# Kernel tuning notes

Measured on AMD Instinct MI355X. Metric: run time of the kernel, lower is better.

The kernel has to match this reference:

```python
import jax, jax.numpy as jnp
from jax import lax
import numpy as np

D_MODEL = 1024
BATCH = 8
SEQ = 4096
DEPTH = 2

CTX_LEN = 256
GRID_W = 64
HEAD_DIM = 64
NA_HEADS = 6
NA_KR = 8
NA_KW = 16
NA_QB = 16
NA_SPAN = NA_QB + NA_KW
SWA_HEADS = 6
SWA_KV_HEADS = 2
SWA_WINDOW = 128
SWA_BLOCK = 128
FNET_GROUPS = 4
FNET_GROUP_DIM = 64
NA_WIDTH = NA_HEADS * HEAD_DIM
SWA_WIDTH = SWA_HEADS * HEAD_DIM
SWA_KV_WIDTH = SWA_KV_HEADS * HEAD_DIM
FNET_WIDTH = FNET_GROUPS * FNET_GROUP_DIM
D_MIX = NA_WIDTH + SWA_WIDTH + FNET_WIDTH
D_IN = 3 * NA_WIDTH + SWA_WIDTH + 2 * SWA_KV_WIDTH + FNET_WIDTH
IN_SPLITS = (NA_WIDTH, 2 * NA_WIDTH, 3 * NA_WIDTH, 3 * NA_WIDTH + SWA_WIDTH,
             3 * NA_WIDTH + SWA_WIDTH + SWA_KV_WIDTH, 3 * NA_WIDTH + SWA_WIDTH + 2 * SWA_KV_WIDTH)
D_FF = 256 * ((8 * D_MODEL // 3 + 255) // 256)
N_SUB = 3
N_MOD = 3 * N_SUB
MACARON_WEIGHT = 0.5
ROPE_BASE = 10000.0
RMS_EPS = 1e-6
NEG_INF = -1e30


def rms_norm(x, g):
    x32 = x.astype(jnp.float32)
    y = x32 * lax.rsqrt(jnp.mean(x32 * x32, axis=-1, keepdims=True) + RMS_EPS)
    return (y * g.astype(jnp.float32)).astype(x.dtype)


def modulate(h, shift, scale):
    return h * (1 + scale) + shift


def swiglu(h, w1, w2):
    gate, up = jnp.split(h @ w1, 2, axis=-1)
    return (jax.nn.silu(gate) * up) @ w2


def rope_half(x, pos):
    half = x.shape[-1] // 2
    inv = ROPE_BASE ** (-jnp.arange(half, dtype=jnp.float32) / half)
    ang = pos[:, None] * inv[None, :]
    cos = jnp.cos(ang)[:, None, :]
    sin = jnp.sin(ang)[:, None, :]
    x1, x2 = x[..., :half], x[..., half:]
    return jnp.concatenate([x1 * cos - x2 * sin, x1 * sin + x2 * cos], axis=-1)


def axial_rope(x):
    s = x.shape[1]
    t = jnp.arange(s)
    rows = (t // GRID_W).astype(jnp.float32)
    cols = (t % GRID_W).astype(jnp.float32)
    x32 = x.astype(jnp.float32)
    a = x.shape[-1] // 2
    out = jnp.concatenate([rope_half(x32[..., :a], rows), rope_half(x32[..., a:], cols)], axis=-1)
    return out.astype(x.dtype)


def _na_column_tables():
    n_jb = GRID_W // NA_QB
    k_start = np.clip(np.arange(n_jb) * NA_QB - NA_KW // 2, 0, GRID_W - NA_SPAN)
    col_idx = k_start[:, None] + np.arange(NA_SPAN)[None, :]
    q_col = np.arange(n_jb)[:, None] * NA_QB + np.arange(NA_QB)[None, :]
    w_start = np.clip(q_col - NA_KW // 2, 0, GRID_W - NA_KW)[..., None]
    k_col = col_idx[:, None, :]
    valid = (k_col >= w_start) & (k_col < w_start + NA_KW)
    offset = np.clip(k_col - q_col[..., None] + NA_KW - 1, 0, 2 * NA_KW - 2)
    return col_idx, valid, offset


def neighbourhood_attention(q, k, v, kc, vc, rpb):
    b, s, h, hd = q.shape
    rows = s // GRID_W
    kr = min(NA_KR, rows)
    n_jb = GRID_W // NA_QB
    n_lat = kr * NA_SPAN
    scale = hd ** -0.5
    col_idx, col_valid, col_off = _na_column_tables()
    qg = q.reshape(b, rows, n_jb, NA_QB, h, hd)
    kg = k.reshape(b, rows, GRID_W, h, hd)[:, :, col_idx]
    vg = v.reshape(b, rows, GRID_W, h, hd)[:, :, col_idx]
    rpb_col = rpb[:, :, col_off]
    valid = jnp.asarray(col_valid)[None, None, :, :, None, :]

    def row_step(r):
        rs = jnp.clip(r - kr // 2, 0, rows - kr)
        q_r = lax.dynamic_index_in_dim(qg, r, axis=1, keepdims=False)
        k_r = lax.dynamic_slice_in_dim(kg, rs, kr, axis=1)
        v_r = lax.dynamic_slice_in_dim(vg, rs, kr, axis=1)
        row_off = rs + jnp.arange(kr) - r + NA_KR - 1
        bias = jnp.transpose(rpb_col[:, row_off], (0, 2, 3, 1, 4)).astype(jnp.float32)
        s_lat = jnp.einsum('bjqhd,bijshd->bhjqis', q_r, k_r).astype(jnp.float32) * scale + bias
        s_lat = jnp.where(valid, s_lat, NEG_INF).reshape(b, h, n_jb, NA_QB, n_lat)
        s_ctx = jnp.einsum('bjqhd,blhd->bhjql', q_r, kc).astype(jnp.float32) * scale
        p = jax.nn.softmax(jnp.concatenate([s_lat, s_ctx], axis=-1), axis=-1).astype(v.dtype)
        p_lat = p[..., :n_lat].reshape(b, h, n_jb, NA_QB, kr, NA_SPAN)
        p_ctx = p[..., n_lat:]
        return (jnp.einsum('bhjqis,bijshd->bjqhd', p_lat, v_r)
                + jnp.einsum('bhjql,blhd->bjqhd', p_ctx, vc))

    out = lax.map(row_step, jnp.arange(rows))
    return jnp.moveaxis(out, 0, 1).reshape(b, s, h * hd)


def window_gqa_attention(q, k, v, kc, vc, sink):
    b, s, h, hd = q.shape
    kvh = k.shape[2]
    g = h // kvh
    n_ctx = kc.shape[1]
    nb = s // SWA_BLOCK
    span = 3 * SWA_BLOCK
    scale = hd ** -0.5
    qb = q.reshape(b, nb, SWA_BLOCK, kvh, g, hd)
    pad = ((0, 0), (SWA_BLOCK, SWA_BLOCK), (0, 0), (0, 0))
    kp = jnp.pad(k, pad)
    vp = jnp.pad(v, pad)
    rel = jnp.arange(span)[None, :] - SWA_BLOCK - jnp.arange(SWA_BLOCK)[:, None]
    in_window = jnp.abs(rel) <= SWA_WINDOW
    sink_l = jnp.broadcast_to(sink.astype(jnp.float32).reshape(1, kvh, g, 1, 1), (b, kvh, g, SWA_BLOCK, 1))

    def block_step(n):
        q_n = lax.dynamic_index_in_dim(qb, n, axis=1, keepdims=False)
        k_n = lax.dynamic_slice_in_dim(kp, n * SWA_BLOCK, span, axis=1)
        v_n = lax.dynamic_slice_in_dim(vp, n * SWA_BLOCK, span, axis=1)
        kpos = (n - 1) * SWA_BLOCK + jnp.arange(span)
        valid = in_window & ((kpos >= 0) & (kpos < s))[None, :]
        s_lat = jnp.einsum('bqkgd,bskd->bkgqs', q_n, k_n).astype(jnp.float32) * scale
        s_lat = jnp.where(valid, s_lat, NEG_INF)
        s_ctx = jnp.einsum('bqkgd,blkd->bkgql', q_n, kc).astype(jnp.float32) * scale
        p = jax.nn.softmax(jnp.concatenate([s_lat, s_ctx, sink_l], axis=-1), axis=-1).astype(v.dtype)
        return (jnp.einsum('bkgqs,bskd->bqkgd', p[..., :span], v_n)
                + jnp.einsum('bkgql,blkd->bqkgd', p[..., span:span + n_ctx], vc))

    out = lax.map(block_step, jnp.arange(nb))
    return jnp.moveaxis(out, 0, 1).reshape(b, s, h * hd)


def context_attention(qc, kc, vc, sink=None):
    b, l, h, hd = qc.shape
    kvh = kc.shape[2]
    g = h // kvh
    q5 = qc.reshape(b, l, kvh, g, hd)
    sc = jnp.einsum('blkgd,bmkd->bkglm', q5, kc).astype(jnp.float32) * hd ** -0.5
    if sink is not None:
        sk = jnp.broadcast_to(sink.astype(jnp.float32).reshape(1, kvh, g, 1, 1), (b, kvh, g, l, 1))
        sc = jnp.concatenate([sc, sk], axis=-1)
    p = jax.nn.softmax(sc, axis=-1)[..., :l].astype(vc.dtype)
    return jnp.einsum('bkglm,bmkd->blkgd', p, vc).reshape(b, l, h * hd)


def fourier_mix(u):
    b, n, _ = u.shape
    u4 = u.astype(jnp.float32).reshape(b, n, FNET_GROUPS, FNET_GROUP_DIM)
    f = jnp.fft.fft2(u4, axes=(1, 3), norm='ortho').real
    return f.reshape(b, n, FNET_WIDTH).astype(u.dtype)


def project_groups(h, w_in):
    b, n, _ = h.shape
    aq, ak, av, bq, bk, bv, fu = jnp.split(h @ w_in, IN_SPLITS, axis=-1)
    heads = lambda t, nh: t.reshape(b, n, nh, HEAD_DIM)
    return (heads(aq, NA_HEADS), heads(ak, NA_HEADS), heads(av, NA_HEADS),
            heads(bq, SWA_HEADS), heads(bk, SWA_KV_HEADS), heads(bv, SWA_KV_HEADS), fu)


def mods_of(m, sub):
    return m[..., 3 * sub, :], m[..., 3 * sub + 1, :], m[..., 3 * sub + 2, :]


def ffn_sublayer(h, m, sub, g_pre, g_post, w1, w2):
    shift, scale, gate = mods_of(m, sub)
    y = swiglu(modulate(rms_norm(h, g_pre[sub]), shift, scale), w1, w2)
    return h + MACARON_WEIGHT * gate * rms_norm(y, g_post[sub])


def hybrid_layer(x, xc, mod, mod_c, g_pre, g_post, w_ffn_in, w_ffn_out, w_in, w_out, na_rpb, swa_sink, ctx_out):
    x = ffn_sublayer(x, mod, 0, g_pre, g_post, w_ffn_in[0], w_ffn_out[0])
    xc = ffn_sublayer(xc, mod_c, 0, g_pre, g_post, w_ffn_in[0], w_ffn_out[0])
    sh, sc, gt = mods_of(mod, 1)
    shc, scc, gtc = mods_of(mod_c, 1)
    h = modulate(rms_norm(x, g_pre[1]), sh, sc)
    hc = modulate(rms_norm(xc, g_pre[1]), shc, scc)
    aq, ak, av, bq, bk, bv, fu = project_groups(h, w_in)
    aqc, akc, avc, bqc, bkc, bvc, fuc = project_groups(hc, w_in)
    bq = axial_rope(bq)
    bk = axial_rope(bk)
    o_a = neighbourhood_attention(aq, ak, av, akc, avc, na_rpb)
    o_b = window_gqa_attention(bq, bk, bv, bkc, bvc, swa_sink)
    o_c = fourier_mix(fu)
    o = jnp.concatenate([o_a, o_b, o_c], axis=-1) @ w_out
    x = x + gt * rms_norm(o, g_post[1])
    x = ffn_sublayer(x, mod, 2, g_pre, g_post, w_ffn_in[1], w_ffn_out[1])
    if ctx_out:
        oc = jnp.concatenate([context_attention(aqc, akc, avc),
                              context_attention(bqc, bkc, bvc, swa_sink),
                              fourier_mix(fuc)], axis=-1) @ w_out
        xc = xc + gtc * rms_norm(oc, g_post[1])
        xc = ffn_sublayer(xc, mod_c, 2, g_pre, g_post, w_ffn_in[1], w_ffn_out[1])
    else:
        xc = None
    return x, xc


def setup_inputs(seed: int = 0) -> dict:
    key = jax.random.key(seed)
    ks = jax.random.split(key, 14)
    nrm = jax.random.normal
    f32 = jnp.float32
    return {
        'x': nrm(ks[0], (BATCH, SEQ, D_MODEL), f32),
        'c': nrm(ks[1], (BATCH, D_MODEL), f32),
        'ctx': nrm(ks[2], (BATCH, CTX_LEN, D_MODEL), f32),
        'c_ctx': nrm(ks[3], (D_MODEL,), f32),
        'w_mod': nrm(ks[4], (DEPTH, D_MODEL, N_MOD * D_MODEL), f32) * (0.5 * D_MODEL ** -0.5),
        'b_mod': nrm(ks[5], (DEPTH, N_MOD * D_MODEL), f32) * 0.01,
        'g_pre': 1.0 + 0.01 * nrm(ks[6], (DEPTH, N_SUB, D_MODEL), f32),
        'g_post': 1.0 + 0.01 * nrm(ks[7], (DEPTH, N_SUB, D_MODEL), f32),
        'w_ffn_in': nrm(ks[8], (DEPTH, 2, D_MODEL, 2 * D_FF), f32) * D_MODEL ** -0.5,
        'w_ffn_out': nrm(ks[9], (DEPTH, 2, D_FF, D_MODEL), f32) * D_FF ** -0.5,
        'w_in': nrm(ks[10], (DEPTH, D_MODEL, D_IN), f32) * D_MODEL ** -0.5,
        'w_out': nrm(ks[11], (DEPTH, D_MIX, D_MODEL), f32) * D_MIX ** -0.5,
        'na_rpb': nrm(ks[12], (DEPTH, NA_HEADS, 2 * NA_KR - 1, 2 * NA_KW - 1), f32) * 0.1,
        'swa_sink': nrm(ks[13], (DEPTH, SWA_HEADS), f32) * 0.5,
    }


def reference(x, c, ctx, c_ctx, w_mod, b_mod, g_pre, g_post, w_ffn_in, w_ffn_out, w_in, w_out, na_rpb, swa_sink):
    b = x.shape[0]
    xc = ctx
    c_act = jax.nn.silu(c)
    cc_act = jax.nn.silu(c_ctx)
    for layer in range(DEPTH):
        mod = (c_act @ w_mod[layer] + b_mod[layer]).reshape(b, 1, N_MOD, D_MODEL)
        mod_c = (cc_act @ w_mod[layer] + b_mod[layer]).reshape(N_MOD, D_MODEL)
        x, xc = hybrid_layer(x, xc, mod, mod_c, g_pre[layer], g_post[layer], w_ffn_in[layer], w_ffn_out[layer],
                             w_in[layer], w_out[layer], na_rpb[layer], swa_sink[layer],
                             ctx_out=(layer < DEPTH - 1))
    return x
```

## Files before the change

kernel.hip:

```cpp
#include <hip/hip_runtime.h>
#include <hip/hip_cooperative_groups.h>
#include <cstdio>
namespace cg = cooperative_groups;

#ifndef PROBE_REP_PH
#define PROBE_REP_PH -1
#endif
#ifndef MK_MULTI
#define MK_MULTI 0
#endif

typedef unsigned short u16;
using bf16x8 = __attribute__((ext_vector_type(8))) short;
using bf16x4 = __attribute__((ext_vector_type(4))) short;
using f32x4  = __attribute__((ext_vector_type(4))) float;
#define DI __device__ __forceinline__

constexpr int D = 1024, NB = 8, SEQ = 4096, CTXL = 256, DFF = 2816, NMOD = 9;
constexpr int NLAT = NB * SEQ;
constexpr int NCTX = NB * CTXL;
constexpr int R = NLAT + NCTX;
constexpr int DIN = 2048, DINX = 2304;
constexpr int NTHREADS = 512;
constexpr float LOG2E = 1.4426950408889634f;
// ... 315 lines not shown
#pragma unroll 4
          for (int c = 0; c < 64; ++c) s += tl[kk * 65 + c] * tw[(m * c) & 63];
          p->wint[(size_t)l * DINX * D + (size_t)(1792 + which * 256 + g * 64 + m) * D + k0 + kk] = f2bf(s);
        } }
      __syncthreads();
    } else if (it < O_DFTC) {
      const int k = (it - O_DFT) & 2047, which = (it - O_DFT) >> 11;
      const int col0 = tid * 8; unsigned w[4];
      for (int e = 0; e < 4; ++e) {
        float v[2];
        for (int q = 0; q < 2; ++q) { const int n = col0 + e * 2 + q; const int j = (k * n) & 4095; const float a = (float)j / 2048.f;
          v[q] = (which ? sinpif(a) : cospif(a)) * (1.f / 512.f); }
        w[e] = pack2(v[0], v[1]);
      }
      uint4 o; o.x = w[0]; o.y = w[1]; o.z = w[2]; o.w = w[3];
      *(uint4*)(p->dft + ((size_t)which * 2048 + k) * 4096 + col0) = o;
    } else if (it < O_GEMV) {
      int k = it - O_DFTC; int col = tid; int n = col & 255; int j = (k * n) & 255; float a = (float)j / 128.f;
      float v = (col < 256) ? cospif(a) * (1.f / 128.f) : -sinpif(a) * (1.f / 128.f);
      p->dftc[k * 512 + col] = f2bf(v);
    } else {
      int i2 = it - O_GEMV; int l = i2 / 144, n0 = (i2 % 144) * 64;
      float* act = tl;
      float* red = tl + 1024 * 12;
      for (int e = tid; e < 9 * 1024; e += NTHREADS) {
        int bb = e >> 10, k = e & 1023; float v = (bb < 8) ? p->c[bb * D + k] : p->c_ctx[k];
        act[k * 12 + bb] = v / (1.f + __expf(-v));
      }
      __syncthreads();
      int col = tid & 63, kg = tid >> 6;
      float a[9]; for (int q = 0; q < 9; ++q) a[q] = 0.f;
      const float* wp = p->w_mod + (size_t)l * D * (NMOD * D) + n0 + col;
#pragma unroll 1
      for (int k0 = kg * 128; k0 < kg * 128 + 128; k0 += 16) {
        float wv[16];
        _Pragma("unroll") for (int j = 0; j < 16; ++j) wv[j] = wp[(size_t)(k0 + j) * (NMOD * D)];
        _Pragma("unroll") for (int j = 0; j < 16; ++j) {
          const int k = k0 + j; const float w = wv[j];
          f32x4 a0 = *(const f32x4*)(act + k * 12), a1 = *(const f32x4*)(act + k * 12 + 4); float a8 = act[k * 12 + 8];
          a[0] += a0[0] * w; a[1] += a0[1] * w; a[2] += a0[2] * w; a[3] += a0[3] * w;
          a[4] += a1[0] * w; a[5] += a1[1] * w; a[6] += a1[2] * w; a[7] += a1[3] * w; a[8] += a8 * w;
        }
      }
      for (int q = 0; q < 9; ++q) red[(kg * 9 + q) * 64 + col] = a[q];
      __syncthreads();
      for (int e = tid; e < 9 * 64; e += NTHREADS) {
        int q = e >> 6, cc = e & 63; float s = 0.f;
        for (int g = 0; g < 8; ++g) s += red[(g * 9 + q) * 64 + cc];
        p->mod[((size_t)l * 9 + q) * (NMOD * D) + n0 + cc] = s + p->b_mod[(size_t)l * (NMOD * D) + n0 + cc];
      }
      __syncthreads();
    }
  }
}

DI float wave_sum(float v) { for (int o = 32; o > 0; o >>= 1) v += __shfl_xor(v, o); return v; }

template <int RPW>
DI void norm_rows(PPtr p, int row0, int lane, int lp, int sp, int ln, int sn, bool first) {
  {
    const bool lat = row0 < NLAT; const int bidx = lat ? (row0 >> 12) : 8;
    const float* xin; float* xout;
    if (lat) { xout = p->out + (size_t)row0 * D; xin = first ? p->x + (size_t)row0 * D : xout; }
    else     { xout = p->xc + (size_t)(row0 - NLAT) * D; xin = first ? p->ctx + (size_t)(row0 - NLAT) * D : xout; }
    f32x4 xv[RPW][4]; uint2 yw[RPW][4];
    _Pragma("unroll") for (int r = 0; r < RPW; ++r) _Pragma("unroll") for (int i = 0; i < 4; ++i) xv[r][i] = *(const f32x4*)(xin + (size_t)r * D + i * 256 + lane * 4);
    if (sp >= 0) {
      _Pragma("unroll") for (int r = 0; r < RPW; ++r) _Pragma("unroll") for (int i = 0; i < 4; ++i) yw[r][i] = *(const uint2*)(p->y + (size_t)(row0 + r) * D + i * 256 + lane * 4);
      const float wgt = (sp == 1) ? 1.f : 0.5f;
      const float* gate = p->mod + ((size_t)lp * 9 + bidx) * (NMOD * D) + (3 * sp + 2) * D;
      const float* gp = p->g_post + ((size_t)lp * 3 + sp) * D;
      f32x4 gg[4];
      _Pragma("unroll") for (int i = 0; i < 4; ++i) { f32x4 g = *(const f32x4*)(gate + i * 256 + lane * 4), q = *(const f32x4*)(gp + i * 256 + lane * 4); gg[i] = g * q * wgt; }
      _Pragma("unroll") for (int r = 0; r < RPW; ++r) {
        f32x4 yv[4]; float ss = 0.f;
        _Pragma("unroll") for (int i = 0; i < 4; ++i) {
          yv[i][0] = __uint_as_float(yw[r][i].x << 16); yv[i][1] = __uint_as_float(yw[r][i].x & 0xffff0000u);
          yv[i][2] = __uint_as_float(yw[r][i].y << 16); yv[i][3] = __uint_as_float(yw[r][i].y & 0xffff0000u);
          _Pragma("unroll") for (int j = 0; j < 4; ++j) ss += yv[i][j] * yv[i][j];
        }
        ss = wave_sum(ss);
        const float rr = rsqrtf(ss * (1.f / D) + 1e-6f);
        _Pragma("unroll") for (int i = 0; i < 4; ++i) {
          _Pragma("unroll") for (int j = 0; j < 4; ++j) xv[r][i][j] += gg[i][j] * (yv[i][j] * rr);
          *(f32x4*)(xout + (size_t)r * D + i * 256 + lane * 4) = xv[r][i];
        }
      }
    }
    if (sn >= 0) {
      const float* sh = p->mod + ((size_t)ln * 9 + bidx) * (NMOD * D) + (3 * sn) * D;
      const float* sc = sh + D;
      const float* gq = p->g_pre + ((size_t)ln * 3 + sn) * D;
      f32x4 ma[4], mb[4];
      _Pragma("unroll") for (int i = 0; i < 4; ++i) {
        f32x4 a = *(const f32x4*)(sh + i * 256 + lane * 4), bb = *(const f32x4*)(sc + i * 256 + lane * 4), q = *(const f32x4*)(gq + i * 256 + lane * 4);
        ma[i] = q * (1.f + bb); mb[i] = a;
      }
      _Pragma("unroll") for (int r = 0; r < RPW; ++r) {
        float ss = 0.f;
        _Pragma("unroll") for (int i = 0; i < 4; ++i) _Pragma("unroll") for (int j = 0; j < 4; ++j) ss += xv[r][i][j] * xv[r][i][j];
        ss = wave_sum(ss);
        const float rr = rsqrtf(ss * (1.f / D) + 1e-6f);
        _Pragma("unroll") for (int i = 0; i < 4; ++i) {
          f32x4 ov = (xv[r][i] * rr) * ma[i] + mb[i];
          *(uint2*)(p->hn + (size_t)(row0 + r) * D + i * 256 + lane * 4) = pack4(ov);
        }
      }
    }
  }
}

DI void phase_norm(PPtr p, int M, int lp, int sp, int ln, int sn, bool first) {
  const int tid = TID(); const int lane = tid & 63;
  const int gw = blockIdx.x * (NTHREADS / 64) + (tid >> 6), nw = gridDim.x * (NTHREADS / 64);
  const int main_rows = (M / (nw * 4)) * (nw * 4);
#pragma unroll 1
  for (int row0 = gw * 4; row0 < main_rows; row0 += nw * 4) norm_rows<4>(p, row0, lane, lp, sp, ln, sn, first);
#pragma unroll 1
  for (int row0 = main_rows + gw; row0 < M; row0 += nw) norm_rows<1>(p, row0, lane, lp, sp, ln, sn, first);
}

struct AttnSt { f32x4 o[4]; float m, l; };
DI float ex2(float x) { return __builtin_amdgcn_exp2f(x); }
DI f32x4 mfma16(bf16x8 a, bf16x8 b, f32x4 c) { return __builtin_amdgcn_mfma_f32_16x16x32_bf16(a, b, c, 0, 0, 0); }
constexpr int ATT_K_BYTES = 576 * 128;
constexpr int ATT_V_BYTES = 64 * (576 * 2 + 16);
constexpr int ATT_LDS = ATT_K_BYTES + ATT_V_BYTES;

template <int NK>
DI void attn_fill(char* lds, const u16* kg, int ldk, const u16* vg, int ldv, int tid) {
  constexpr int PV = NK * 2 + 16, NCH = NK * 8 / NTHREADS;
  uint4 kr[NCH], vr[NCH];
  _Pragma("unroll") for (int i = 0; i < NCH; ++i) { const int id = tid + i * NTHREADS, key = id >> 3, c = id & 7;
    kr[i] = *(const uint4*)(kg + (size_t)key * ldk + c * 8); }
  _Pragma("unroll") for (int i = 0; i < NCH; ++i) { const int id = tid + i * NTHREADS, dim = id / (NK / 8), cc = id % (NK / 8);
    vr[i] = *(const uint4*)(vg + (size_t)dim * ldv + cc * 8); }
  _Pragma("unroll") for (int i = 0; i < NCH; ++i) { const int id = tid + i * NTHREADS, key = id >> 3, c = id & 7;
    *(uint4*)(lds + key * 128 + ((c ^ (key & 7)) << 4)) = kr[i]; }
  _Pragma("unroll") for (int i = 0; i < NCH; ++i) { const int id = tid + i * NTHREADS, dim = id / (NK / 8), cc = id % (NK / 8);
    *(uint4*)(lds + ATT_K_BYTES + dim * PV + cc * 16) = vr[i]; }
}

DI void lds_qk(const char* lds, int kk0, int kk1, int quad, bf16x8 q0, bf16x8 q1, f32x4& s0, f32x4& s1) {
  const char* r0 = lds + kk0 * 128; const char* r1 = lds + kk1 * 128;
  const bf16x8 k00 = *(const bf16x8*)(r0 + ((quad ^ (kk0 & 7)) << 4)), k01 = *(const bf16x8*)(r0 + (((4 + quad) ^ (kk0 & 7)) << 4));
  const bf16x8 k10 = *(const bf16x8*)(r1 + ((quad ^ (kk1 & 7)) << 4)), k11 = *(const bf16x8*)(r1 + (((4 + quad) ^ (kk1 & 7)) << 4));
  const f32x4 z = {0.f, 0.f, 0.f, 0.f};
  s0 = mfma16(k00, q0, z); s0 = mfma16(k01, q1, s0);
  s1 = mfma16(k10, q0, z); s1 = mfma16(k11, q1, s1);
}
DI void lds_pv(AttnSt& st, f32x4 s0, f32x4 s1, const char* lds, int pv, int fr, int kv0, int kv1) {
  float mx = fmaxf(fmaxf(fmaxf(s0[0], s0[1]), fmaxf(s0[2], s0[3])), fmaxf(fmaxf(s1[0], s1[1]), fmaxf(s1[2], s1[3])));
  mx = fmaxf(mx, __shfl_xor(mx, 16)); mx = fmaxf(mx, __shfl_xor(mx, 32));
  if (__builtin_amdgcn_ballot_w64(mx > st.m + 6.f)) {
    const float mn = fmaxf(st.m, mx), alpha = ex2(st.m - mn);
    st.m = mn; st.l *= alpha;
    _Pragma("unroll") for (int dt = 0; dt < 4; ++dt) st.o[dt] *= alpha;
  }
  const float mn = st.m;
  f32x4 p0, p1; float ls = 0.f;
  _Pragma("unroll") for (int j = 0; j < 4; ++j) { p0[j] = ex2(s0[j] - mn); p1[j] = ex2(s1[j] - mn); ls += p0[j] + p1[j]; }
  st.l += ls;
  union { bf16x8 v; uint2 h[2]; } pf; pf.h[0] = pack4(p0); pf.h[1] = pack4(p1);
  const char* vb = lds + ATT_K_BYTES + fr * pv;
  _Pragma("unroll") for (int dt = 0; dt < 4; ++dt) {
    union { bf16x8 v; uint2 h[2]; } vf;
    vf.h[0] = *(const uint2*)(vb + dt * 16 * pv + kv0 * 2); vf.h[1] = *(const uint2*)(vb + dt * 16 * pv + kv1 * 2);
    st.o[dt] = mfma16(vf.v, pf.v, st.o[dt]);
  }
}

DI void lds_qk2(const char* kA, const char* kB, int koff, bf16x8 q0, bf16x8 q1, f32x4& s0, f32x4& s1) {
  const bf16x8 k00 = *(const bf16x8*)(kA + koff), k01 = *(const bf16x8*)(kB + koff);
  const bf16x8 k10 = *(const bf16x8*)(kA + koff + 2048), k11 = *(const bf16x8*)(kB + koff + 2048);
  const f32x4 z = {0.f, 0.f, 0.f, 0.f};
  s0 = mfma16(k00, q0, z); s0 = mfma16(k01, q1, s0);
  s1 = mfma16(k10, q0, z); s1 = mfma16(k11, q1, s1);
}
template <int PV>
DI void lds_pv2(AttnSt& st, f32x4 s0, f32x4 s1, const char* vB, int voff) {
  float mx = fmaxf(fmaxf(fmaxf(s0[0], s0[1]), fmaxf(s0[2], s0[3])), fmaxf(fmaxf(s1[0], s1[1]), fmaxf(s1[2], s1[3])));
  mx = fmaxf(mx, __shfl_xor(mx, 16)); mx = fmaxf(mx, __shfl_xor(mx, 32));
  if (__builtin_amdgcn_ballot_w64(mx > st.m + 6.f)) {
    const float mn = fmaxf(st.m, mx), alpha = ex2(st.m - mn);
    st.m = mn; st.l *= alpha;
    _Pragma("unroll") for (int dt = 0; dt < 4; ++dt) st.o[dt] *= alpha;
  }
  const float mn = st.m;
  f32x4 p0, p1; float ls = 0.f;
  _Pragma("unroll") for (int j = 0; j < 4; ++j) { p0[j] = ex2(s0[j] - mn); p1[j] = ex2(s1[j] - mn); ls += p0[j] + p1[j]; }
  st.l += ls;
  union { bf16x8 v; uint2 h[2]; } pf; pf.h[0] = pack4(p0); pf.h[1] = pack4(p1);
  _Pragma("unroll") for (int dt = 0; dt < 4; ++dt) {
    union { bf16x8 v; uint2 h[2]; } vf;
    vf.h[0] = *(const uint2*)(vB + dt * 16 * PV + voff); vf.h[1] = *(const uint2*)(vB + dt * 16 * PV + voff + 32);
    st.o[dt] = mfma16(vf.v, pf.v, st.o[dt]);
  }
}

DI void attn_block(PPtr p, char* lds, int layer, int type, int b, int h, int idx, u16* o) {
  const int tid = TID(), wave = tid >> 6, lane = tid & 63, fr = lane & 15, quad = lane >> 4;
  const bool isA = (type == 0 || type == 2);
  const int kvh = h / 3, ldk = isA ? 384 : 128;
  const u16* Kall = isA ? p->ak + h * 64 : p->bk + kvh * 64;
  const u16* Kc = Kall + (size_t)(NLAT + b * CTXL) * ldk;
  const u16* Vc = isA ? p->avTc + (size_t)((b * 6 + h) * 64) * CTXL : p->bvTc + (size_t)((b * 2 + kvh) * 64) * CTXL;
  const u16* Vl = isA ? p->avT + (size_t)((b * 6 + h) * 64) * SEQ : p->bvT + (size_t)((b * 2 + kvh) * 64) * SEQ;
  int row;
  if (type == 0) row = b * SEQ + (idx * 2 + (wave >> 2)) * 64 + (wave & 3) * 16 + fr;
  else if (type == 1) row = b * SEQ + idx * 128 + wave * 16 + fr;
  else row = NLAT + b * CTXL + (idx * 8 + wave) * 16 + fr;
  const u16* qp = (isA ? p->aq : p->bq) + (size_t)row * 384 + h * 64 + quad * 8;
  const bf16x8 q0 = *(const bf16x8*)qp, q1 = *(const bf16x8*)(qp + 32);
  AttnSt st; for (int d = 0; d < 4; ++d) st.o[d] = f32x4{0.f, 0.f, 0.f, 0.f}; st.m = -1e30f; st.l = 0.f;
  __syncthreads();
  if (type == 0) {
    const int r0 = idx * 2, r = r0 + (wave >> 2), jb = wave & 3;
    const int kb = min(min(max(r0 - 4, 0), 56), 55);
    attn_fill<576>(lds, Kall + (size_t)(b * SEQ + kb * 64) * ldk, ldk, Vl + kb * 64, SEQ, tid);
    float* rpb = (float*)(lds + ATT_LDS + 64);
    if (tid < 15 * 31) rpb[tid] = p->na_rpb[((size_t)layer * 6 + h) * (15 * 31) + tid] * LOG2E;
    __syncthreads();
    const int rs = min(max(r - 4, 0), 56), kst = min(max(jb * 16 - 8, 0), 32), qc = jb * 16 + fr, ws = min(max(qc - 8, 0), 48);
    const int kbase0 = (rs - kb) * 64 + kst;
    const char* kA = lds + (kbase0 + fr) * 128 + ((quad ^ (fr & 7)) << 4);
    const char* kB = lds + (kbase0 + fr) * 128 + (((4 + quad) ^ (fr & 7)) << 4);
    const char* vB = lds + ATT_K_BYTES + fr * (576 * 2 + 16) + quad * 8 + kbase0 * 2;
    const float* rb0 = rpb + (rs - r + 7) * 31;
    bool va[4], vb[4]; const float* ba[4]; const float* bb[4];
    _Pragma("unroll") for (int j = 0; j < 4; ++j) {
      const int kc0 = kst + quad * 4 + j, kc1 = kc0 + 16;
      va[j] = (kc0 >= ws) && (kc0 < ws + 16); vb[j] = (kc1 >= ws) && (kc1 < ws + 16);
      ba[j] = rb0 + min(max(kc0 - qc + 15, 0), 30); bb[j] = rb0 + min(max(kc1 - qc + 15, 0), 30);
    }
    _Pragma("unroll") for (int i = 0; i < 8; ++i) {
      f32x4 s0, s1;
      lds_qk2(kA, kB, i * 8192, q0, q1, s0, s1);
      _Pragma("unroll") for (int j = 0; j < 4; ++j) {
        s0[j] = va[j] ? s0[j] + ba[j][i * 31] : -1e30f;
        s1[j] = vb[j] ? s1[j] + bb[j][i * 31] : -1e30f;
      }
      lds_pv2<576 * 2 + 16>(st, s0, s1, vB, i * 128);
    }
    __syncthreads();
  } else if (type == 1) {
    const int p0 = idx * 128, kb = min(max(p0 - 128, 0), SEQ - 384);
    attn_fill<384>(lds, Kall + (size_t)(b * SEQ + kb) * ldk, ldk, Vl + kb, SEQ, tid);
    __syncthreads();
    const int q0pos = p0 + wave * 16, qpos = q0pos + fr;
#pragma unroll 1
    for (int i = 0; i < 9; ++i) {
      const int ks = q0pos - 128 + i * 32;
      if (ks + 32 <= 0 || ks >= SEQ) continue;
      const int kl = ks - kb;
      f32x4 s0, s1;
      lds_qk(lds, min(max(kl + fr, 0), 383), min(max(kl + 16 + fr, 0), 383), quad, q0, q1, s0, s1);
      _Pragma("unroll") for (int j = 0; j < 4; ++j) {
        const int k0 = ks + quad * 4 + j, k1 = k0 + 16, d0 = k0 - qpos, d1 = k1 - qpos;
        s0[j] = ((d0 >= -128) && (d0 <= 128) && (k0 >= 0) && (k0 < SEQ)) ? s0[j] : -1e30f;
        s1[j] = ((d1 >= -128) && (d1 <= 128) && (k1 >= 0) && (k1 < SEQ)) ? s1[j] : -1e30f;
      }
      lds_pv(st, s0, s1, lds, 384 * 2 + 16, fr, min(max(kl + quad * 4, 0), 380), min(max(kl + 16 + quad * 4, 0), 380));
    }
    __syncthreads();
  }
  attn_fill<256>(lds, Kc, ldk, Vc, CTXL, tid);
  __syncthreads();
  { const char* kA = lds + fr * 128 + ((quad ^ (fr & 7)) << 4);
    const char* kB = lds + fr * 128 + (((4 + quad) ^ (fr & 7)) << 4);
    const char* vB = lds + ATT_K_BYTES + fr * (256 * 2 + 16) + quad * 8;
    _Pragma("unroll") for (int i = 0; i < 8; ++i) {
      f32x4 s0, s1;
      lds_qk2(kA, kB, i * 4096, q0, q1, s0, s1);
      lds_pv2<256 * 2 + 16>(st, s0, s1, vB, i * 64);
    } }
  float l = st.l; l += __shfl_xor(l, 16); l += __shfl_xor(l, 32);
  if (!isA) l += ex2(p->swa_sink[layer * 6 + h] * LOG2E - st.m);
  const float inv = 1.f / l;
  u16* orow = o + (size_t)row * D + (isA ? 0 : 384) + h * 64;
  _Pragma("unroll") for (int dt = 0; dt < 4; ++dt) *(uint2*)(orow + dt * 16 + quad * 4) = pack4(st.o[dt] * inv);
}

struct LFr { bf16x8 k00, k01, k10, k11; uint2 v[8]; };
DI void lds_load(LFr& f, const char* lds, int pv, int fr, int quad, int kk0, int kk1, int kv0, int kv1) {
  const char* r0 = lds + kk0 * 128; const char* r1 = lds + kk1 * 128;
  f.k00 = *(const bf16x8*)(r0 + ((quad ^ (kk0 & 7)) << 4)); f.k01 = *(const bf16x8*)(r0 + (((4 + quad) ^ (kk0 & 7)) << 4));
  f.k10 = *(const bf16x8*)(r1 + ((quad ^ (kk1 & 7)) << 4)); f.k11 = *(const bf16x8*)(r1 + (((4 + quad) ^ (kk1 & 7)) << 4));
  const char* vb = lds + ATT_K_BYTES + fr * pv;
  _Pragma("unroll") for (int dt = 0; dt < 4; ++dt) { f.v[dt * 2] = *(const uint2*)(vb + dt * 16 * pv + kv0 * 2); f.v[dt * 2 + 1] = *(const uint2*)(vb + dt * 16 * pv + kv1 * 2); }
}
DI void frag_qk(const LFr& f, bf16x8 q0, bf16x8 q1, f32x4& s0, f32x4& s1) {
  const f32x4 z = {0.f, 0.f, 0.f, 0.f};
  s0 = mfma16(f.k00, q0, z); s0 = mfma16(f.k01, q1, s0);
  s1 = mfma16(f.k10, q0, z); s1 = mfma16(f.k11, q1, s1);
}
DI void frag_pv(AttnSt& st, f32x4 s0, f32x4 s1, const LFr& f) {
  float mx = fmaxf(fmaxf(fmaxf(s0[0], s0[1]), fmaxf(s0[2], s0[3])), fmaxf(fmaxf(s1[0], s1[1]), fmaxf(s1[2], s1[3])));
  mx = fmaxf(mx, __shfl_xor(mx, 16)); mx = fmaxf(mx, __shfl_xor(mx, 32));
  if (__builtin_amdgcn_ballot_w64(mx > st.m + 6.f)) {
    const float mn = fmaxf(st.m, mx), alpha = ex2(st.m - mn);
    st.m = mn; st.l *= alpha;
    _Pragma("unroll") for (int dt = 0; dt < 4; ++dt) st.o[dt] *= alpha;
  }
  const float mn = st.m;
  f32x4 p0, p1; float ls = 0.f;
  _Pragma("unroll") for (int j = 0; j < 4; ++j) { p0[j] = ex2(s0[j] - mn); p1[j] = ex2(s1[j] - mn); ls += p0[j] + p1[j]; }
  st.l += ls;
  union { bf16x8 v; uint2 h[2]; } pf; pf.h[0] = pack4(p0); pf.h[1] = pack4(p1);
  _Pragma("unroll") for (int dt = 0; dt < 4; ++dt) {
    union { bf16x8 v; uint2 h[2]; } vf; vf.h[0] = f.v[dt * 2]; vf.h[1] = f.v[dt * 2 + 1];
    st.o[dt] = mfma16(vf.v, pf.v, st.o[dt]);
  }
}

DI void attn_block_swa3(PPtr p, char* lds, int layer, int b, int kvh, int idx, u16* o) {
  const int tid = TID(), wave = tid >> 6, lane = tid & 63, fr = lane & 15, quad = lane >> 4;
  const int ldk = 128;
  const u16* Kall = p->bk + kvh * 64;
  const u16* Kc = Kall + (size_t)(NLAT + b * CTXL) * ldk;
  const u16* Vc = p->bvTc + (size_t)((b * 2 + kvh) * 64) * CTXL;
  const u16* Vl = p->bvT + (size_t)((b * 2 + kvh) * 64) * SEQ;
  const int p0 = idx * 128, q0pos = p0 + wave * 16, qpos = q0pos + fr, row = b * SEQ + qpos;
  bf16x8 q0[3], q1[3]; AttnSt st[3];
  _Pragma("unroll") for (int hh = 0; hh < 3; ++hh) {
    const u16* qp = p->bq + (size_t)row * 384 + (kvh * 3 + hh) * 64 + quad * 8;
    q0[hh] = *(const bf16x8*)qp; q1[hh] = *(const bf16x8*)(qp + 32);
    for (int d = 0; d < 4; ++d) st[hh].o[d] = f32x4{0.f, 0.f, 0.f, 0.f}; st[hh].m = -1e30f; st[hh].l = 0.f;
  }
  __syncthreads();
  const int kb = min(max(p0 - 128, 0), SEQ - 384);
  attn_fill<384>(lds, Kall + (size_t)(b * SEQ + kb) * ldk, ldk, Vl + kb, SEQ, tid);
  __syncthreads();
#pragma unroll 1
  for (int i = 0; i < 9; ++i) {
    const int ks = q0pos - 128 + i * 32;
    if (ks + 32 <= 0 || ks >= SEQ) continue;
    const int kl = ks - kb;
    LFr f;
    lds_load(f, lds, 384 * 2 + 16, fr, quad, min(max(kl + fr, 0), 383), min(max(kl + 16 + fr, 0), 383),
             min(max(kl + quad * 4, 0), 380), min(max(kl + 16 + quad * 4, 0), 380));
    bool v0[4], v1[4];
    _Pragma("unroll") for (int j = 0; j < 4; ++j) {
      const int k0 = ks + quad * 4 + j, k1 = k0 + 16, d0 = k0 - qpos, d1 = k1 - qpos;
      v0[j] = (d0 >= -128) && (d0 <= 128) && (k0 >= 0) && (k0 < SEQ); v1[j] = (d1 >= -128) && (d1 <= 128) && (k1 >= 0) && (k1 < SEQ);
    }
    _Pragma("unroll") for (int hh = 0; hh < 3; ++hh) {
      f32x4 s0, s1;
      frag_qk(f, q0[hh], q1[hh], s0, s1);
      _Pragma("unroll") for (int j = 0; j < 4; ++j) { s0[j] = v0[j] ? s0[j] : -1e30f; s1[j] = v1[j] ? s1[j] : -1e30f; }
      frag_pv(st[hh], s0, s1, f);
    }
  }
  __syncthreads();
  attn_fill<256>(lds, Kc, ldk, Vc, CTXL, tid);
  __syncthreads();
#pragma unroll 1
  for (int i = 0; i < 8; ++i) {
    LFr f;
    lds_load(f, lds, 256 * 2 + 16, fr, quad, i * 32 + fr, i * 32 + 16 + fr, i * 32 + quad * 4, i * 32 + 16 + quad * 4);
    _Pragma("unroll") for (int hh = 0; hh < 3; ++hh) { f32x4 s0, s1; frag_qk(f, q0[hh], q1[hh], s0, s1); frag_pv(st[hh], s0, s1, f); }
  }
  _Pragma("unroll") for (int hh = 0; hh < 3; ++hh) {
    const int hq = kvh * 3 + hh;
    float l = st[hh].l; l += __shfl_xor(l, 16); l += __shfl_xor(l, 32);
    l += ex2(p->swa_sink[layer * 6 + hq] * LOG2E - st[hh].m);
    const float inv = 1.f / l;
    u16* orow = o + (size_t)row * D + 384 + hq * 64;
    _Pragma("unroll") for (int dt = 0; dt < 4; ++dt) *(uint2*)(orow + dt * 16 + quad * 4) = pack4(st[hh].o[dt] * inv);
  }
}

DI void phase_mixer(PPtr p, char* shmc, int layer, int rep) {
  volatile int* s_item = (volatile int*)(shmc + ATT_LDS);
  u16* o = p->hn;
  const bool ctx_out = (layer == 0);
  const int nNA = 1536, nSWA = 512, nC = ctx_out ? 192 : 0;
  const int total = nNA + nSWA + nC;
  const int tid = TID();
  for (;;) {
    __syncthreads();
    if (tid == 0) *s_item = (int)atomicAdd(p->ctr + layer + 2 * rep, 1u);
    __syncthreads();
    const int it = __builtin_amdgcn_readfirstlane(*s_item);
    if (it >= total) break;
    int type, b, h, idx;
    if (it < nNA) { type = 0; int bh = it >> 5; idx = it & 31; b = bh / 6; h = bh % 6; }
    else if (it < nNA + nSWA) { type = 1; int id = it - nNA; int bkv = id >> 5; idx = id & 31; b = bkv >> 1; h = bkv & 1; }
    else { int id = it - nNA - nSWA; type = 2 + id / 96; int r2 = id % 96; int bh = r2 >> 1; idx = r2 & 1; b = bh / 6; h = bh % 6; }
    if (type == 1) attn_block_swa3(p, shmc, layer, b, h, idx, o); else attn_block(p, shmc, layer, type, b, h, idx, o);
  }
}

DI void phase_fnet_combine(PPtr p) {
  const int tid = TID(); const int gt = blockIdx.x * NTHREADS + tid, nthr = gridDim.x * NTHREADS;
  u16* o = p->hn;
#pragma unroll 1
  for (int id = gt; id < NB * 2048 * 32; id += nthr) {
    const int c8 = (id & 31) * 8, k = (id >> 5) & 2047, b = id >> 16;
    const uint4 e = *(const uint4*)(p->eo + ((size_t)b * 2048 + k) * 256 + c8);
    const uint4 q = *(const uint4*)(p->eo + ((size_t)(NB + b) * 2048 + k) * 256 + c8);
    const unsigned ew[4] = {e.x, e.y, e.z, e.w}, qw[4] = {q.x, q.y, q.z, q.w}; unsigned f1[4], f2[4];
    _Pragma("unroll") for (int i = 0; i < 4; ++i) {
      const float el = __uint_as_float(ew[i] << 16), eh = __uint_as_float(ew[i] & 0xffff0000u), ql = __uint_as_float(qw[i] << 16), qh = __uint_as_float(qw[i] & 0xffff0000u);
      f1[i] = pack2(el - ql, eh - qh); f2[i] = pack2(el + ql, eh + qh);
    }
    uint4 v1; v1.x = f1[0]; v1.y = f1[1]; v1.z = f1[2]; v1.w = f1[3];
    *(uint4*)(o + ((size_t)b * SEQ + k) * D + 768 + c8) = v1;
    if (k > 0) { uint4 v2; v2.x = f2[0]; v2.y = f2[1]; v2.z = f2[2]; v2.w = f2[3]; *(uint4*)(o + ((size_t)b * SEQ + (SEQ - k)) * D + 768 + c8) = v2; }
  }
  const int gw = gt >> 6, lane = tid & 63;
#pragma unroll 1
  for (int id = gw; id < NB * 256; id += (nthr >> 6)) {
    const int b = id >> 8, ch = id & 255;
    const u16* pr = p->pqT + ((size_t)b * 256 + ch) * SEQ;
    float sacc = 0.f;
    _Pragma("unroll") for (int i = 0; i < 8; ++i) {
      const uint4 v = *(const uint4*)(pr + (i * 64 + lane) * 8);
      const unsigned vw[4] = {v.x, v.y, v.z, v.w};
      _Pragma("unroll") for (int j = 0; j < 4; ++j) sacc += __uint_as_float(vw[j] << 16) - __uint_as_float(vw[j] & 0xffff0000u);
    }
    sacc = wave_sum(sacc);
    if (lane == 0) o[((size_t)b * SEQ + 2048) * D + 768 + ch] = f2bf(sacc * (1.f / 512.f));
  }
}

#define XB_TMO      128
#define XB_XCNT(j)  (256  + 64 * (j))
#define XB_XSUB(j)  (1280 + 64 * (j))
#define XB_XGEN(j)  (2304 + 64 * (j))
#define XB_TOP      3328
#define XB_TOPGEN   3392
#define XCD_BAR_WORDS 3456
#define XB_SPIN_CAP (1u << 18)
#define LAS __attribute__((address_space(3)))
DI unsigned xb_ld(unsigned* p)              { return __hip_atomic_load(p, __ATOMIC_RELAXED, __HIP_MEMORY_SCOPE_AGENT); }
DI unsigned xb_add(unsigned* p, unsigned v) { return __hip_atomic_fetch_add(p, v, __ATOMIC_RELAXED, __HIP_MEMORY_SCOPE_AGENT); }
DI unsigned xb_xcc_id() { return (unsigned)__builtin_amdgcn_s_getreg((3 << 11) | 20) & 0xFu; }
#define XB_SPIN(cond, bar) do { unsigned _sp = 0; while (cond) { __builtin_amdgcn_s_sleep(1); \
    if ((++_sp & 255u) == 0u) { if (xb_ld(&(bar)[XB_TMO])) break; if (_sp > XB_SPIN_CAP) { atomicAdd(&(bar)[XB_TMO], 1u); break; } } } } while (0)
struct XcdBarrier { unsigned* bar; unsigned x; volatile LAS unsigned* st; };
DI XcdBarrier xcd_barrier_post(unsigned* bar, volatile LAS unsigned* st) {
    XcdBarrier b; b.bar = bar; b.x = xb_xcc_id(); b.st = st;
    if (threadIdx.x == 0) (void)xb_add(&bar[XB_XCNT(b.x)], 1u);
    return b;
}
DI void xcd_barrier_complete(unsigned* bar, unsigned x, unsigned& nloc, unsigned& nx) {
    const unsigned G = gridDim.x * gridDim.y * gridDim.z;
    unsigned sum, cnt, mine, sp = 0u;
    for (;;) {
        sum = 0u; cnt = 0u; mine = 0u;
#pragma unroll
        for (unsigned j = 0; j < 16; ++j) { const unsigned c = xb_ld(&bar[XB_XCNT(j)]); sum += c; cnt += (c > 0u) ? 1u : 0u; mine = (j == x) ? c : mine; }
        if (sum == G) break;
        __builtin_amdgcn_s_sleep(1);
        if ((++sp & 255u) == 0u) { if (xb_ld(&bar[XB_TMO])) break; if (sp > XB_SPIN_CAP) { atomicAdd(&bar[XB_TMO], 1u); break; } }
    }
    nloc = mine > 0u ? mine : 1u; nx = cnt > 0u ? cnt : 1u;
}
DI void xcd_barrier(const XcdBarrier& b) {
    asm volatile("s_waitcnt vmcnt(0)" ::: "memory");
    __syncthreads();
    if (threadIdx.x == 0) {
        unsigned* bar = b.bar;
        __builtin_amdgcn_s_waitcnt(0);
        unsigned nloc = b.st[0], nx = b.st[1];
        if (nloc == 0u) { xcd_barrier_complete(bar, b.x, nloc, nx); b.st[0] = nloc; b.st[1] = nx; }
        const unsigned old = xb_add(&bar[XB_XSUB(b.x)], 1u);
        const unsigned gen = old / nloc;
        if (old + 1u == (gen + 1u) * nloc) {
            __builtin_amdgcn_fence(__ATOMIC_RELEASE, "agent");
            asm volatile("s_waitcnt vmcnt(0)" ::: "memory");
            const unsigned og = xb_add(&bar[XB_TOP], 1u);
            const unsigned tg = og / nx;
            if (og + 1u == (tg + 1u) * nx) xb_add(&bar[XB_TOPGEN], 1u);
            else XB_SPIN(xb_ld(&bar[XB_TOPGEN]) == tg, bar);
            __builtin_amdgcn_fence(__ATOMIC_ACQUIRE, "agent");
            xb_add(&bar[XB_XGEN(b.x)], 1u);
            asm volatile("s_waitcnt vmcnt(0)" ::: "memory");
        } else {
            XB_SPIN(xb_ld(&bar[XB_XGEN(b.x)]) == gen, bar);
            __builtin_amdgcn_fence(__ATOMIC_ACQUIRE, "agent");
            asm volatile("s_waitcnt vmcnt(0)" ::: "memory");
        }
    }
    __syncthreads();
}

constexpr int N_PHASES = 2 + 2 * 10;

__global__ void __launch_bounds__(NTHREADS) mega_kernel(Params p_arg, int ph_lo, int ph_hi) {
  extern __shared__ __attribute__((aligned(16))) char shmc[];
  u16* shm = (u16*)shmc;
  PPtr p = (PPtr)__builtin_amdgcn_kernarg_segment_ptr();
  volatile LAS unsigned* xst = (volatile LAS unsigned*)(shmc + XB_ST_OFF);
  if (threadIdx.x == 0) { xst[0] = 0u; xst[1] = 0u; }
  __syncthreads();
  const XcdBarrier xb = xcd_barrier_post(p->bar, xst);
#pragma unroll 1
  for (int ph = ph_lo; ph < ph_hi; ++ph) {
    p = pp_fresh(p);
    const int l = (ph >= 2) ? (ph - 2) / 10 : 0, s = (ph >= 2) ? (ph - 2) % 10 : -1;
    const int Mfull = R, Mlate = (l == 0) ? R : NLAT;
#pragma unroll 1
    for (int rep = 0; rep < ((ph == PROBE_REP_PH) ? 2 : 1); ++rep) {
    GemmDesc g{}; g.ntiles = 0;
    if (s == 0)      g = GemmDesc{p->hn, p->w1t + (size_t)(l * 2 + 0) * 2 * DFF * D, p->h,  Mfull, 2 * DFF, D,    1, 0, 3, 0, p->w2t + (size_t)(l * 2 + 0) * D * DFF, p->ctr + 8 + l * 2};
    else if (s == 1) g = GemmDesc{p->h,  p->w2t + (size_t)(l * 2 + 0) * D * DFF,     p->y,  NLAT,  D,       DFF,  0, D, 0, 0};
    else if (s == 3) g = GemmDesc{p->hn, p->wint + (size_t)l * DINX * D,             nullptr, Mfull, DINX,  D,    2, 0, 2, 0};
    else if (s == 4) g = GemmDesc{p->dft, p->pqT,                                    p->hn, 0,     0,       4096, 0, D, 1, 0};
    else if (s == 5) g = GemmDesc{p->hn, p->woutt + (size_t)l * D * D,               p->y,  Mlate, D,       D,    0, D, 0, 0};
    else if (s == 7) g = GemmDesc{p->hn, p->w1t + (size_t)(l * 2 + 1) * 2 * DFF * D, p->h,  Mlate, 2 * DFF, D,    1, 0, (l == 0) ? 3 : 0, 0, p->w2t + (size_t)(l * 2 + 1) * D * DFF, p->ctr + 8 + l * 2 + 1};
    else if (s == 8) g = GemmDesc{p->h,  p->w2t + (size_t)(l * 2 + 1) * D * DFF,     p->y,  NLAT,  D,       DFF,  0, D, 0, 0};
    if (s == 5) { phase_fnet_combine(p); xcd_barrier(xb); }
    g.ntiles = (g.mode == 1) ? (128 + (l == 0 ? 8 : 0)) : (g.mode == 3) ? (R / BM) * (2 * DFF / BM) + (NCTX / BM) * (D / BM) : (g.M / BM) * (g.N / BM);
    if (g.ntiles > 0) gemm_run(shm, p, g);
    if (ph == 0) phase_prep(p, shmc);
    else if (ph == 1 || s == 2 || s == 6 || s == 9) {
      int M = Mlate, lp = l, sp = -1, ln = l, sn = -1; bool first = false;
      if (ph == 1) { M = R; sn = 0; first = true; }
      else if (s == 2) { M = Mfull; sp = 0; sn = 1; first = (l == 0); }
      else if (s == 6) { sp = 1; sn = 2; }
      else { sp = 2; ln = l + 1; sn = (l == 0) ? 0 : -1; }
      phase_norm(p, M, lp, sp, ln, sn, first);
    } else if (s == 4) phase_mixer(p, shmc, l, rep);
    }
    if (ph + 1 < ph_hi) {
      if (ph_hi > 1000) cg::this_grid().sync();
      xcd_barrier(xb);
    }
  }
}

extern "C" void kernel_launch(void* const* d_in, const int* in_sizes, int n_in, void* d_out, int out_size, void* d_ws, size_t ws_size,
                              hipStream_t stream) {
  Params p{};
  p.x = (const float*)d_in[0]; p.c = (const float*)d_in[1]; p.ctx = (const float*)d_in[2]; p.c_ctx = (const float*)d_in[3];
  p.w_mod = (const float*)d_in[4]; p.b_mod = (const float*)d_in[5]; p.g_pre = (const float*)d_in[6]; p.g_post = (const float*)d_in[7];
  p.w_ffn_in = (const float*)d_in[8]; p.w_ffn_out = (const float*)d_in[9]; p.w_in = (const float*)d_in[10]; p.w_out = (const float*)d_in[11];
  p.na_rpb = (const float*)d_in[12]; p.swa_sink = (const float*)d_in[13];
  p.out = (float*)d_out;
  char* w = (char*)d_ws; size_t off = 0;
  auto take = [&](size_t bytes) { char* r = w + off; off += (bytes + 255) & ~(size_t)255; return r; };
  p.ctr = (unsigned*)take(256);
  p.bar = (unsigned*)take(XCD_BAR_WORDS * 4);
  p.mod = (float*)take((size_t)2 * 9 * NMOD * D * 4);
  p.xc = (float*)take((size_t)NCTX * D * 4);
  p.w1t = (u16*)take((size_t)4 * 2 * DFF * D * 2);
  p.w2t = (u16*)take((size_t)4 * D * DFF * 2);
  p.wint = (u16*)take((size_t)2 * DINX * D * 2);
  p.woutt = (u16*)take((size_t)2 * D * D * 2);
  p.dft = (u16*)take((size_t)2 * 2048 * 4096 * 2);
  p.eo = (u16*)take((size_t)2 * NB * 2048 * 256 * 2);
  p.dftc = (u16*)take((size_t)256 * 512 * 2);
  p.hn = (u16*)take((size_t)R * D * 2);
  p.y = (u16*)take((size_t)R * D * 2);
  p.h = (u16*)take((size_t)R * DFF * 2);
  { char* q = (char*)p.h; size_t o2 = 0; auto tk = [&](size_t bytes) { char* r = q + o2; o2 += (bytes + 255) & ~(size_t)255; return (u16*)r; };
    p.aq = tk((size_t)R * 384 * 2); p.ak = tk((size_t)R * 384 * 2); p.bq = tk((size_t)R * 384 * 2); p.bk = tk((size_t)R * 128 * 2);
    p.avT = tk((size_t)NB * 6 * 64 * SEQ * 2); p.avTc = tk((size_t)NB * 6 * 64 * CTXL * 2);
    p.bvT = tk((size_t)NB * 2 * 64 * SEQ * 2); p.bvTc = tk((size_t)NB * 2 * 64 * CTXL * 2);
    p.pqT = tk((size_t)NB * 256 * 2 * SEQ * 2); p.pqTc = tk((size_t)NB * 256 * 2 * CTXL * 2);
    if (o2 > (size_t)R * DFF * 2) { fprintf(stderr, "alias overflow\n"); return; } }
  if (off > ws_size) { fprintf(stderr, "workspace too small: need %zu have %zu\n", off, ws_size); return; }

  (void)hipMemsetAsync(p.bar, 0, XCD_BAR_WORDS * 4, stream);
  static int grid_blocks = 0;
  if (!grid_blocks) {
    int dev = 0, cus = 0, per_cu = 0;
    (void)hipGetDevice(&dev);
    (void)hipDeviceGetAttribute(&cus, hipDeviceAttributeMultiprocessorCount, dev);
    (void)hipFuncSetAttribute((const void*)mega_kernel, hipFuncAttributeMaxDynamicSharedMemorySize, LDS_BYTES);
    (void)hipOccupancyMaxActiveBlocksPerMultiprocessor(&per_cu, (const void*)mega_kernel, NTHREADS, LDS_BYTES);
    if (per_cu < 1) fprintf(stderr, "occupancy query says %d blocks/CU\n", per_cu);
    grid_blocks = cus > 0 ? cus : 256;
  }
#if MK_MULTI
  for (int ph = 0; ph < N_PHASES; ++ph)
    hipLaunchKernelGGL(mega_kernel, dim3(grid_blocks), dim3(NTHREADS), LDS_BYTES, stream, p, ph, ph + 1);
#else
  int ph_lo = 0, ph_hi = N_PHASES;
  void* args[] = {&p, &ph_lo, &ph_hi};
  hipError_t e = hipLaunchCooperativeKernel((const void*)mega_kernel, dim3(grid_blocks), dim3(NTHREADS), args, LDS_BYTES, stream);
  if (e != hipSuccess) fprintf(stderr, "cooperative launch failed: %s (grid %d)\n", hipGetErrorString(e), grid_blocks);
#endif
}
```

Measured before the change: 3.942 ms.

## Make online-softmax rescale unconditional and overlap ctx out-projection with FNet combine

The three attention PV helpers drop the wave-ballot lazy-rescale branch and always rescale the running max, sum and output accumulators by alpha each step. This makes the code branch-free at the cost of extra multiplies per step. In layer 0 the out-projection phase is split: the context-row GEMM (NCTX rows) runs first, mostly on blocks 0-31, while the remaining blocks run the FNet combine, followed by a barrier and then the latent GEMM. The aim is to hide the combine pass behind useful GEMM work instead of running it as a separate serialized step.

```diff
diff --git a/kernel.hip b/kernel.hip
--- a/kernel.hip
+++ b/kernel.hip
@@ -491,20 +491,17 @@
 DI void lds_pv(AttnSt& st, f32x4 s0, f32x4 s1, const char* lds, int pv, int fr, int kv0, int kv1) {
   float mx = fmaxf(fmaxf(fmaxf(s0[0], s0[1]), fmaxf(s0[2], s0[3])), fmaxf(fmaxf(s1[0], s1[1]), fmaxf(s1[2], s1[3])));
   mx = fmaxf(mx, __shfl_xor(mx, 16)); mx = fmaxf(mx, __shfl_xor(mx, 32));
-  if (__builtin_amdgcn_ballot_w64(mx > st.m + 6.f)) {
-    const float mn = fmaxf(st.m, mx), alpha = ex2(st.m - mn);
-    st.m = mn; st.l *= alpha;
-    _Pragma("unroll") for (int dt = 0; dt < 4; ++dt) st.o[dt] *= alpha;
-  }
-  const float mn = st.m;
+  const float mn = fmaxf(st.m, mx), alpha = ex2(st.m - mn);
+  st.m = mn;
   f32x4 p0, p1; float ls = 0.f;
   _Pragma("unroll") for (int j = 0; j < 4; ++j) { p0[j] = ex2(s0[j] - mn); p1[j] = ex2(s1[j] - mn); ls += p0[j] + p1[j]; }
-  st.l += ls;
+  st.l = st.l * alpha + ls;
   union { bf16x8 v; uint2 h[2]; } pf; pf.h[0] = pack4(p0); pf.h[1] = pack4(p1);
   const char* vb = lds + ATT_K_BYTES + fr * pv;
   _Pragma("unroll") for (int dt = 0; dt < 4; ++dt) {
     union { bf16x8 v; uint2 h[2]; } vf;
     vf.h[0] = *(const uint2*)(vb + dt * 16 * pv + kv0 * 2); vf.h[1] = *(const uint2*)(vb + dt * 16 * pv + kv1 * 2);
+    st.o[dt] *= alpha;
     st.o[dt] = mfma16(vf.v, pf.v, st.o[dt]);
   }
 }
@@ -520,19 +517,16 @@
 DI void lds_pv2(AttnSt& st, f32x4 s0, f32x4 s1, const char* vB, int voff) {
   float mx = fmaxf(fmaxf(fmaxf(s0[0], s0[1]), fmaxf(s0[2], s0[3])), fmaxf(fmaxf(s1[0], s1[1]), fmaxf(s1[2], s1[3])));
   mx = fmaxf(mx, __shfl_xor(mx, 16)); mx = fmaxf(mx, __shfl_xor(mx, 32));
-  if (__builtin_amdgcn_ballot_w64(mx > st.m + 6.f)) {
-    const float mn = fmaxf(st.m, mx), alpha = ex2(st.m - mn);
-    st.m = mn; st.l *= alpha;
-    _Pragma("unroll") for (int dt = 0; dt < 4; ++dt) st.o[dt] *= alpha;
-  }
-  const float mn = st.m;
+  const float mn = fmaxf(st.m, mx), alpha = ex2(st.m - mn);
+  st.m = mn;
   f32x4 p0, p1; float ls = 0.f;
   _Pragma("unroll") for (int j = 0; j < 4; ++j) { p0[j] = ex2(s0[j] - mn); p1[j] = ex2(s1[j] - mn); ls += p0[j] + p1[j]; }
-  st.l += ls;
+  st.l = st.l * alpha + ls;
   union { bf16x8 v; uint2 h[2]; } pf; pf.h[0] = pack4(p0); pf.h[1] = pack4(p1);
   _Pragma("unroll") for (int dt = 0; dt < 4; ++dt) {
     union { bf16x8 v; uint2 h[2]; } vf;
     vf.h[0] = *(const uint2*)(vB + dt * 16 * PV + voff); vf.h[1] = *(const uint2*)(vB + dt * 16 * PV + voff + 32);
+    st.o[dt] *= alpha;
     st.o[dt] = mfma16(vf.v, pf.v, st.o[dt]);
   }
 }
@@ -636,18 +630,15 @@
 DI void frag_pv(AttnSt& st, f32x4 s0, f32x4 s1, const LFr& f) {
   float mx = fmaxf(fmaxf(fmaxf(s0[0], s0[1]), fmaxf(s0[2], s0[3])), fmaxf(fmaxf(s1[0], s1[1]), fmaxf(s1[2], s1[3])));
   mx = fmaxf(mx, __shfl_xor(mx, 16)); mx = fmaxf(mx, __shfl_xor(mx, 32));
-  if (__builtin_amdgcn_ballot_w64(mx > st.m + 6.f)) {
-    const float mn = fmaxf(st.m, mx), alpha = ex2(st.m - mn);
-    st.m = mn; st.l *= alpha;
-    _Pragma("unroll") for (int dt = 0; dt < 4; ++dt) st.o[dt] *= alpha;
-  }
-  const float mn = st.m;
+  const float mn = fmaxf(st.m, mx), alpha = ex2(st.m - mn);
+  st.m = mn;
   f32x4 p0, p1; float ls = 0.f;
   _Pragma("unroll") for (int j = 0; j < 4; ++j) { p0[j] = ex2(s0[j] - mn); p1[j] = ex2(s1[j] - mn); ls += p0[j] + p1[j]; }
-  st.l += ls;
+  st.l = st.l * alpha + ls;
   union { bf16x8 v; uint2 h[2]; } pf; pf.h[0] = pack4(p0); pf.h[1] = pack4(p1);
   _Pragma("unroll") for (int dt = 0; dt < 4; ++dt) {
     union { bf16x8 v; uint2 h[2]; } vf; vf.h[0] = f.v[dt * 2]; vf.h[1] = f.v[dt * 2 + 1];
+    st.o[dt] *= alpha;
     st.o[dt] = mfma16(vf.v, pf.v, st.o[dt]);
   }
 }
@@ -730,8 +721,9 @@
   }
 }
 
-DI void phase_fnet_combine(PPtr p) {
-  const int tid = TID(); const int gt = blockIdx.x * NTHREADS + tid, nthr = gridDim.x * NTHREADS;
+DI void phase_fnet_combine(PPtr p, int first) {
+  if ((int)blockIdx.x < first) return;
+  const int tid = TID(); const int gt = ((int)blockIdx.x - first) * NTHREADS + tid, nthr = ((int)gridDim.x - first) * NTHREADS;
   u16* o = p->hn;
 #pragma unroll 1
   for (int id = gt; id < NB * 2048 * 32; id += nthr) {
@@ -840,19 +832,24 @@
     p = pp_fresh(p);
     const int l = (ph >= 2) ? (ph - 2) / 10 : 0, s = (ph >= 2) ? (ph - 2) % 10 : -1;
     const int Mfull = R, Mlate = (l == 0) ? R : NLAT;
-#pragma unroll 1
-    for (int rep = 0; rep < ((ph == PROBE_REP_PH) ? 2 : 1); ++rep) {
+    const bool split5 = (s == 5 && l == 0 && gridDim.x > 64);
+#pragma unroll 1
+    for (int rep = 0; rep < ((ph == PROBE_REP_PH || split5) ? 2 : 1); ++rep) {
     GemmDesc g{}; g.ntiles = 0;
     if (s == 0)      g = GemmDesc{p->hn, p->w1t + (size_t)(l * 2 + 0) * 2 * DFF * D, p->h,  Mfull, 2 * DFF, D,    1, 0, 3, 0, p->w2t + (size_t)(l * 2 + 0) * D * DFF, p->ctr + 8 + l * 2};
     else if (s == 1) g = GemmDesc{p->h,  p->w2t + (size_t)(l * 2 + 0) * D * DFF,     p->y,  NLAT,  D,       DFF,  0, D, 0, 0};
     else if (s == 3) g = GemmDesc{p->hn, p->wint + (size_t)l * DINX * D,             nullptr, Mfull, DINX,  D,    2, 0, 2, 0};
     else if (s == 4) g = GemmDesc{p->dft, p->pqT,                                    p->hn, 0,     0,       4096, 0, D, 1, 0};
-    else if (s == 5) g = GemmDesc{p->hn, p->woutt + (size_t)l * D * D,               p->y,  Mlate, D,       D,    0, D, 0, 0};
+    else if (s == 5) {
+      if (split5 && rep == 0) g = GemmDesc{p->hn + (size_t)NLAT * D, p->woutt + (size_t)l * D * D, p->y + (size_t)NLAT * D, NCTX, D, D, 0, D, 0, 0};
+      else                    g = GemmDesc{p->hn, p->woutt + (size_t)l * D * D, p->y, split5 ? NLAT : Mlate, D, D, 0, D, 0, 0};
+    }
     else if (s == 7) g = GemmDesc{p->hn, p->w1t + (size_t)(l * 2 + 1) * 2 * DFF * D, p->h,  Mlate, 2 * DFF, D,    1, 0, (l == 0) ? 3 : 0, 0, p->w2t + (size_t)(l * 2 + 1) * D * DFF, p->ctr + 8 + l * 2 + 1};
     else if (s == 8) g = GemmDesc{p->h,  p->w2t + (size_t)(l * 2 + 1) * D * DFF,     p->y,  NLAT,  D,       DFF,  0, D, 0, 0};
-    if (s == 5) { phase_fnet_combine(p); xcd_barrier(xb); }
+    if (s == 5 && !split5) { phase_fnet_combine(p, 0); xcd_barrier(xb); }
     g.ntiles = (g.mode == 1) ? (128 + (l == 0 ? 8 : 0)) : (g.mode == 3) ? (R / BM) * (2 * DFF / BM) + (NCTX / BM) * (D / BM) : (g.M / BM) * (g.N / BM);
     if (g.ntiles > 0) gemm_run(shm, p, g);
+    if (split5 && rep == 0) { phase_fnet_combine(p, 32); xcd_barrier(xb); }
     if (ph == 0) phase_prep(p, shmc);
     else if (ph == 1 || s == 2 || s == 6 || s == 9) {
       int M = Mlate, lp = l, sp = -1, ln = l, sn = -1; bool first = false;
```

Result: no change. 3.893 ms (-1.2%).
